# Performance work log

Hardware: AMD Instinct MI355X
Metric: run time of the kernel (lower is better)

## Reference

```python
import functools
import jax, jax.numpy as jnp
from jax import lax
import numpy as np

D_MODEL = 2048
BATCH = 2
SEQ = 4096
DEPTH = 1
DEC_BATCH = 32
DEC_SEQ = 4
PAST_LEN = 8192
PAGE_SIZE = 128

D_MIX = D_MODEL
D_RNN = D_MIX // 2
LRU_BLOCKS = 8
LRU_BW = D_RNN // LRU_BLOCKS
CONV_W = 4
LRU_C = 8.0
HEAD_DIM = 128
N_Q_HEADS = (D_MIX - D_RNN) // HEAD_DIM
N_KV_HEADS = 4
GQA_GROUP = N_Q_HEADS // N_KV_HEADS
IDX_HEADS = 8
IDX_DIM = 64
TOPK_MAX = 256
Q_BLOCK = 128
D_FF = 5504
LN_EPS = 1e-5
ALPHA = (2.0 * DEPTH) ** 0.25
BETA = (8.0 * DEPTH) ** -0.25
ATTN_SCALE = HEAD_DIM ** -0.5
IDX_SCALE = IDX_DIM ** -0.5
IDX_W_SCALE = IDX_HEADS ** -0.5
SPLIT_SIZES = (D_RNN, D_RNN, N_Q_HEADS * HEAD_DIM, N_KV_HEADS * HEAD_DIM,
               N_KV_HEADS * HEAD_DIM, IDX_HEADS * IDX_DIM, IDX_DIM, IDX_HEADS)
D_IN = sum(SPLIT_SIZES)
SPLIT_POINTS = tuple(int(s) for s in np.cumsum(SPLIT_SIZES)[:-1])


def layer_norm(x, g, b):
    xf = x.astype(jnp.float32)
    mu = jnp.mean(xf, axis=-1, keepdims=True)
    var = jnp.mean(jnp.square(xf - mu), axis=-1, keepdims=True)
    return ((xf - mu) * lax.rsqrt(var + LN_EPS) * g + b).astype(x.dtype)


def swiglu(x, w_gu, w_down):
    gate, up = jnp.split(x @ w_gu, 2, axis=-1)
    return (jax.nn.silu(gate) * up) @ w_down


def causal_conv(x, buf, w, b):
    T = x.shape[1]
    xp = jnp.concatenate([buf.astype(x.dtype), x], axis=1)
    out = b + w[0] * xp[:, 0:T]
    for j in range(1, CONV_W):
        out = out + w[j] * xp[:, j:j + T]
    return out, xp[:, -(CONV_W - 1):]


def rg_lru(xc, h0, w_a, b_a, w_i, b_i, lam):
    B, T, _ = xc.shape
    xb = xc.reshape(B, T, LRU_BLOCKS, LRU_BW)
    r = jax.nn.sigmoid((jnp.einsum('btnc,ncd->btnd', xb, w_a).reshape(B, T, D_RNN) + b_a).astype(jnp.float32))
    i = jax.nn.sigmoid((jnp.einsum('btnc,ncd->btnd', xb, w_i).reshape(B, T, D_RNN) + b_i).astype(jnp.float32))
    log_a = -LRU_C * r * jax.nn.softplus(-lam.astype(jnp.float32))
    a = jnp.exp(log_a)
    u = jnp.sqrt(-jnp.expm1(2.0 * log_a)) * i * xc.astype(jnp.float32)
    u = u.at[:, 0].add(a[:, 0] * h0.astype(jnp.float32))

    def combine(left, right):
        return (left[0] * right[0], right[0] * left[1] + right[1])

    _, h = lax.associative_scan(combine, (a, u), axis=1)
    return h, h[:, -1]


def indexer_scores(qi, wi, ki):
    s = jax.nn.relu(jnp.einsum('bqhd,bld->bqhl', qi, ki).astype(jnp.float32) * IDX_SCALE)
    return jnp.einsum('bqhl,bqh->bql', s, wi.astype(jnp.float32) * IDX_W_SCALE)


def attend_selected(q, kg, vg, valid):
    B, Q = q.shape[:2]
    qg = q.reshape(B, Q, N_KV_HEADS, GQA_GROUP, HEAD_DIM)
    logits = jnp.einsum('bqngd,bqsnd->bqngs', qg, kg).astype(jnp.float32) * ATTN_SCALE
    logits = jnp.where(valid[:, :, None, None, :], logits, -jnp.inf)
    p = jax.nn.softmax(logits, axis=-1).astype(vg.dtype)
    o = jnp.einsum('bqngs,bqsnd->bqngd', p, vg)
    return o.reshape(B, Q, N_Q_HEADS * HEAD_DIM)


def select_and_attend(q, scores, admissible, t_pos, topk, gather):
    scores = jnp.where(admissible[None], scores, -jnp.inf)
    _, idx = lax.top_k(scores, topk)
    valid = idx <= t_pos[None, :, None]
    kg, vg = gather(idx)
    return attend_selected(q, kg, vg, valid)


def prompt_sparse_attention(q, k, v, qi, ki, wi):
    B, S = q.shape[:2]
    topk = min(TOPK_MAX, S // 4)
    n_blk = S // Q_BLOCK
    key_pos = jnp.arange(S)

    def to_blocks(a):
        return jnp.moveaxis(a.reshape((B, n_blk, Q_BLOCK) + a.shape[2:]), 1, 0)

    def gather(idx):
        take = jax.vmap(lambda rows, ii: rows[ii])
        return take(k, idx), take(v, idx)

    def one_block(args):
        qb, qib, wib, blk = args
        t = blk * Q_BLOCK + jnp.arange(Q_BLOCK)
        scores = indexer_scores(qib, wib, ki)
        admissible = key_pos[None, :] <= t[:, None]
        return select_and_attend(qb, scores, admissible, t, topk, gather)

    out = lax.map(one_block, (to_blocks(q), to_blocks(qi), to_blocks(wi), jnp.arange(n_blk)))
    return jnp.moveaxis(out, 0, 1).reshape(B, S, N_Q_HEADS * HEAD_DIM)


def sample_sparse_attention(q, k, v, qi, ki, wi, cache_k, cache_v, cache_k_idx, page_table):
    B, T = q.shape[:2]
    n_past = page_table.shape[1] * PAGE_SIZE
    L = n_past + T
    topk = min(TOPK_MAX, L // 4)
    past_ki = cache_k_idx[page_table].reshape(B, n_past, IDX_DIM)
    keys_idx = jnp.concatenate([past_ki, ki.astype(past_ki.dtype)], axis=1)
    t = n_past + jnp.arange(T)
    scores = indexer_scores(qi, wi, keys_idx)
    admissible = jnp.arange(L)[None, :] <= t[:, None]

    def gather(idx):
        in_past = idx < n_past
        pidx = jnp.minimum(idx, n_past - 1)
        phys = jax.vmap(lambda pt, ii: pt[ii])(page_table, pidx // PAGE_SIZE)
        off = pidx % PAGE_SIZE
        nidx = jnp.clip(idx - n_past, 0, T - 1)
        take = jax.vmap(lambda rows, ii: rows[ii])

        def pick(pool, new):
            past_rows = pool[phys, off]
            new_rows = take(new, nidx).astype(past_rows.dtype)
            return jnp.where(in_past[..., None, None], past_rows, new_rows)

        return pick(cache_k, k), pick(cache_v, v)

    return select_and_attend(q, scores, admissible, t, topk, gather)


def decoder_layer(x, attn_fn, conv_buf, h0, ln1_g, ln1_b, ffn1_w_gu, ffn1_w_down, w_in,
                  conv_w, conv_b, lru_w_a, lru_b_a, lru_w_i, lru_b_i, lru_lambda, w_out,
                  ln2_g, ln2_b, ffn2_w_gu, ffn2_w_down, ln3_g, ln3_b):
    B, T, _ = x.shape
    x = layer_norm(ALPHA * x + 0.5 * swiglu(x, ffn1_w_gu, ffn1_w_down), ln1_g, ln1_b)
    xr, gr, q, k, v, qi, ki, wi = jnp.split(x @ w_in, SPLIT_POINTS, axis=-1)
    xc, conv_state = causal_conv(xr, conv_buf, conv_w, conv_b)
    h, h_last = rg_lru(xc, h0, lru_w_a, lru_b_a, lru_w_i, lru_b_i, lru_lambda)
    rnn_out = h.astype(x.dtype) * jax.nn.gelu(gr)
    q = q.reshape(B, T, N_Q_HEADS, HEAD_DIM)
    k = k.reshape(B, T, N_KV_HEADS, HEAD_DIM)
    v = v.reshape(B, T, N_KV_HEADS, HEAD_DIM)
    qi = qi.reshape(B, T, IDX_HEADS, IDX_DIM)
    attn_out = attn_fn(q, k, v, qi, ki, wi)
    mix = jnp.concatenate([rnn_out, attn_out.astype(x.dtype)], axis=-1) @ w_out
    x = layer_norm(ALPHA * x + mix, ln2_g, ln2_b)
    x = layer_norm(ALPHA * x + 0.5 * swiglu(x, ffn2_w_gu, ffn2_w_down), ln3_g, ln3_b)
    return x, k, v, ki, conv_state, h_last


def setup_inputs(seed: int = 0) -> dict:
    key = jax.random.key(seed)
    ks = jax.random.split(key, 32)
    n_pages = PAST_LEN // PAGE_SIZE
    n_used = DEC_BATCH * n_pages
    n_pool = n_used + n_used // 4

    def nrm(k, shape, scale):
        return jax.random.normal(k, shape, jnp.float32) * scale

    u = jax.random.uniform(ks[19], (DEPTH, D_RNN), jnp.float32, minval=0.9, maxval=0.999)
    s = u ** (1.0 / LRU_C)
    return {
        'x_prompt': nrm(ks[0], (BATCH, SEQ, D_MODEL), 1.0),
        'x_sample': nrm(ks[1], (DEC_BATCH, DEC_SEQ, D_MODEL), 1.0),
        'cache_k': nrm(ks[2], (DEPTH, n_pool, PAGE_SIZE, N_KV_HEADS, HEAD_DIM), 1.0),
        'cache_v': nrm(ks[3], (DEPTH, n_pool, PAGE_SIZE, N_KV_HEADS, HEAD_DIM), 1.0),
        'cache_k_idx': nrm(ks[4], (DEPTH, n_pool, PAGE_SIZE, IDX_DIM), 1.0),
        'state_conv': nrm(ks[5], (DEPTH, DEC_BATCH, CONV_W - 1, D_RNN), 1.0),
        'state_rnn': nrm(ks[6], (DEPTH, DEC_BATCH, D_RNN), 0.5),
        'page_table': jax.random.permutation(ks[7], n_pool)[:n_used].reshape(DEC_BATCH, n_pages).astype(jnp.int32),
        'ln1_g': 1.0 + nrm(ks[8], (DEPTH, D_MODEL), 0.01),
        'ln1_b': nrm(ks[9], (DEPTH, D_MODEL), 0.01),
        'ffn1_w_gu': nrm(ks[10], (DEPTH, D_MODEL, 2 * D_FF), D_MODEL ** -0.5),
        'ffn1_w_down': nrm(ks[11], (DEPTH, D_FF, D_MODEL), BETA * D_FF ** -0.5),
        'w_in': nrm(ks[12], (DEPTH, D_MODEL, D_IN), D_MODEL ** -0.5),
        'conv_w': nrm(ks[13], (DEPTH, CONV_W, D_RNN), CONV_W ** -0.5),
        'conv_b': nrm(ks[14], (DEPTH, D_RNN), 0.01),
        'lru_w_a': nrm(ks[15], (DEPTH, LRU_BLOCKS, LRU_BW, LRU_BW), LRU_BW ** -0.5),
        'lru_b_a': nrm(ks[16], (DEPTH, D_RNN), 0.01),
        'lru_w_i': nrm(ks[17], (DEPTH, LRU_BLOCKS, LRU_BW, LRU_BW), LRU_BW ** -0.5),
        'lru_b_i': nrm(ks[18], (DEPTH, D_RNN), 0.01),
        'lru_lambda': jnp.log(s) - jnp.log1p(-s),
        'w_out': nrm(ks[20], (DEPTH, D_MIX, D_MODEL), BETA * D_MIX ** -0.5),
        'ln2_g': 1.0 + nrm(ks[21], (DEPTH, D_MODEL), 0.01),
        'ln2_b': nrm(ks[22], (DEPTH, D_MODEL), 0.01),
        'ffn2_w_gu': nrm(ks[23], (DEPTH, D_MODEL, 2 * D_FF), D_MODEL ** -0.5),
        'ffn2_w_down': nrm(ks[24], (DEPTH, D_FF, D_MODEL), BETA * D_FF ** -0.5),
        'ln3_g': 1.0 + nrm(ks[25], (DEPTH, D_MODEL), 0.01),
        'ln3_b': nrm(ks[26], (DEPTH, D_MODEL), 0.01),
    }


def reference(x_prompt, x_sample, cache_k, cache_v, cache_k_idx, state_conv, state_rnn, page_table,
              ln1_g, ln1_b, ffn1_w_gu, ffn1_w_down, w_in, conv_w, conv_b, lru_w_a, lru_b_a,
              lru_w_i, lru_b_i, lru_lambda, w_out, ln2_g, ln2_b, ffn2_w_gu, ffn2_w_down, ln3_g, ln3_b):
    B = x_prompt.shape[0]
    y_p, y_s = x_prompt, x_sample
    kp_l, vp_l, kip_l, cp_l, hp_l = [], [], [], [], []
    ks_l, vs_l, kis_l, cs_l, hs_l = [], [], [], [], []
    for l in range(DEPTH):
        lw = dict(ln1_g=ln1_g[l], ln1_b=ln1_b[l], ffn1_w_gu=ffn1_w_gu[l], ffn1_w_down=ffn1_w_down[l],
                  w_in=w_in[l], conv_w=conv_w[l], conv_b=conv_b[l], lru_w_a=lru_w_a[l],
                  lru_b_a=lru_b_a[l], lru_w_i=lru_w_i[l], lru_b_i=lru_b_i[l],
                  lru_lambda=lru_lambda[l], w_out=w_out[l], ln2_g=ln2_g[l], ln2_b=ln2_b[l],
                  ffn2_w_gu=ffn2_w_gu[l], ffn2_w_down=ffn2_w_down[l], ln3_g=ln3_g[l], ln3_b=ln3_b[l])
        y_p, kp, vp, kip, cp, hp = decoder_layer(
            y_p, prompt_sparse_attention,
            jnp.zeros((B, CONV_W - 1, D_RNN), y_p.dtype), jnp.zeros((B, D_RNN), jnp.float32), **lw)
        sample_attn = functools.partial(sample_sparse_attention, cache_k=cache_k[l], cache_v=cache_v[l],
                                        cache_k_idx=cache_k_idx[l], page_table=page_table)
        y_s, ksm, vsm, kism, csm, hsm = decoder_layer(y_s, sample_attn, state_conv[l], state_rnn[l], **lw)
        kp_l.append(kp); vp_l.append(vp); kip_l.append(kip); cp_l.append(cp); hp_l.append(hp)
        ks_l.append(ksm); vs_l.append(vsm); kis_l.append(kism); cs_l.append(csm); hs_l.append(hsm)
    return (y_p, y_s,
            jnp.stack(kp_l), jnp.stack(vp_l), jnp.stack(kip_l), jnp.stack(cp_l), jnp.stack(hp_l),
            jnp.stack(ks_l), jnp.stack(vs_l), jnp.stack(kis_l), jnp.stack(cs_l), jnp.stack(hs_l))
```

## Files before the change

### kernel.hip

```cpp
#include <hip/hip_runtime.h>
#include <stdint.h>

namespace pg8 {
#define PG8_LAS __attribute__((address_space(3)))
typedef unsigned short bf16_t;
typedef short bf16x8 __attribute__((ext_vector_type(8)));
typedef float f32x4 __attribute__((ext_vector_type(4)));
typedef unsigned u32x4 __attribute__((ext_vector_type(4)));
constexpr int BM = 256, BK = 64, HALF = 128, HTB = HALF * BK * 2  , STAGE_BYTES = 8 * HTB, NXCD = 8, WGM = 8;

__host__ __device__ __forceinline__ int lds_byte(int r, int c) { const int st = (r >> 4) * 2 + (c >> 5), rr = r & 15, cc = c & 31, ob = rr * 64 + cc * 2; return st * 1024 + (ob ^ (((ob >> 9) & 1) << 5)); }
__host__ __device__ __forceinline__ void stage_rc(int b, int& R, int& C) { const int st = b / 1024, sb = b % 1024, swz = sb ^ (((sb >> 9) & 1) << 5); R = (st >> 1) * 16 + swz / 64; C = (st & 1) * 32 + (swz % 64) / 2; }
__host__ __device__ __forceinline__ int perm32(int rho) { const int n = rho >> 4, i = rho & 15; return 8 * (i >> 2) + 4 * n + (i & 3); }

struct Unit { int pm, pn, k0, nt, aux; };
struct Gemm { const bf16_t* A; const bf16_t* Bt; int M, N, K; };

struct StaticOrder {
    int nM, nN, nwg, G, c, ntk;
    __host__ __device__ __forceinline__ void init(int M, int N, int G_, int c_, int K_ = 0) { nM = M / BM; nN = N / BM; nwg = nM * nN; G = G_; c = c_; ntk = K_ / BK; }
    __host__ __device__ __forceinline__ bool next(int i, Unit& u) const {
        const long L = (long)i * G + c; if (L >= nwg) return false;
        int wgid = (int)L; { const int q = nwg / NXCD, r = nwg % NXCD, xcd = wgid % NXCD, off = wgid / NXCD; wgid = (xcd < r ? xcd * (q + 1) : r * (q + 1) + (xcd - r) * q) + off; }
        const int nig = WGM * nN, gid = wgid / nig, fm = gid * WGM, gsz = (nM - fm) < WGM ? (nM - fm) : WGM;
// ... 237 lines not shown
constexpr size_t WS_KIL = WS_KIH + al256((size_t)MPAD * 64 * 2);
constexpr size_t WS_ZEND = WS_KIL + al256((size_t)MPAD * 64 * 2);
constexpr size_t WS_CATB = WS_ZEND;
constexpr size_t WS_HL = WS_CATB + al256((size_t)MPAD * D * 2);
constexpr size_t WS_PP = WS_HL + al256((size_t)MT * DRNN * 4);
constexpr size_t WS_GI = WS_PP + al256((size_t)MT * DRNN * 4);
constexpr size_t WS_SCP = WS_GI + al256((size_t)MT * DRNN * 4);
constexpr size_t WS_SCS = WS_SCP + al256((size_t)MP * SEQ * 4);
constexpr size_t WS_SEL = WS_SCS + al256((size_t)MS * SCS_LD * 4);
constexpr size_t WS_NSEL = WS_SEL + al256((size_t)MT * TOPK * 4);
constexpr size_t WS_SUMA = WS_NSEL + al256((size_t)MT * 4);
constexpr size_t WS_SUMH = WS_SUMA + al256((size_t)130 * DRNN * 4);
constexpr size_t WS_WAT = WS_SUMH + al256((size_t)130 * DRNN * 4);
constexpr size_t WS_WIT = WS_WAT + al256((size_t)8 * 128 * 128 * 2);
constexpr size_t WS_BM = WS_WIT + al256((size_t)8 * 128 * 128 * 2);
constexpr size_t WS_QB = WS_BM + al256((size_t)MP * 64 * 8);
constexpr size_t WS_KB = WS_QB + al256((size_t)MPAD * 1024 * 2);
constexpr size_t WS_VB = WS_KB + al256((size_t)MPAD * 512 * 2);
constexpr size_t WS_END = WS_VB + al256((size_t)MPAD * 512 * 2);
constexpr size_t WS_PS = WS_END;
constexpr size_t WS_END2 = WS_PS + al256((size_t)21 * MS * D * 4);
constexpr size_t WS_ST = WS_END2;
constexpr size_t WS_END3 = WS_ST + al256((size_t)2 * MP * 2 * 4);
constexpr size_t WS_CTR = WS_CTL + 32768;

constexpr int NWAVES = 8, NTHREADS = 512;
#ifndef REP_6
#define REP_6 1
#endif
#ifndef MID_DUP
#define MID_DUP 0
#endif
#ifndef REP_G
#define REP_G 1
#endif
#ifndef REP_T
#define REP_T 1
#endif
#ifndef REP_5
#define REP_5 2
#endif
constexpr int LDS_STAGE = 131072, LDS_MISC = 134144, LDS_BYTES = 135168;

struct Params {
    const float* in[27];
    float* out;
    unsigned char* ws;
    int ph_lo, ph_hi, li, pad_;
};

__device__ __forceinline__ unsigned cvt_pk_bf16(float lo, float hi) { unsigned r; asm volatile("v_cvt_pk_bf16_f32 %0, %1, %2" : "=v"(r) : "v"(lo), "v"(hi)); return r; }
__device__ __forceinline__ int fresh_tid() { int t = threadIdx.x; asm volatile("" : "+v"(t)); return t; }
__device__ __forceinline__ float sigmoidf_(float x) { return 1.0f / (1.0f + expf(-x)); }
__device__ __forceinline__ float gelu_tanh(float x) { return 0.5f * x * (1.0f + tanhf(0.7978845608028654f * (x + 0.044715f * x * x * x))); }
__device__ __forceinline__ bf16_t f2bf(float f) { return (bf16_t)(cvt_pk_bf16(f, 0.f) & 0xffffu); }

struct EpiSwiGLU {
    static constexpr bool PERM = true, AFTER_DRAIN = false;
    bf16_t* H;
    __device__ __forceinline__ void operator()(const f32x4 (&acc)[2][2][4][2], const pg8::Unit& u, int wr, int wc, int fr, int fq) const {
        const int row0 = u.pm * 256 + wr * 64 + fr, col0 = u.pn * 128 + wc * 32 + 8 * fq;
#pragma unroll
        for (int ai = 0; ai < 2; ++ai)
#pragma unroll
            for (int m = 0; m < 4; ++m) {
                bf16_t* rowp = H + (size_t)(row0 + ai * 128 + m * 16) * DFF + col0;
                float h[8];
#pragma unroll
                for (int n = 0; n < 2; ++n)
#pragma unroll
                    for (int j = 0; j < 4; ++j) {
                        const float g = acc[ai][0][m][n][j], up = acc[ai][1][m][n][j];
                        const float sg = __builtin_amdgcn_rcpf(1.0f + __builtin_amdgcn_exp2f(-1.4426950408889634f * g));
                        h[n * 4 + j] = g * sg * up;
                    }
                u32x4 w; w.x = cvt_pk_bf16(h[0], h[1]); w.y = cvt_pk_bf16(h[2], h[3]); w.z = cvt_pk_bf16(h[4], h[5]); w.w = cvt_pk_bf16(h[6], h[7]);
                *(u32x4*)rowp = w;
            }
    }
};
struct EpiResid {
    static constexpr bool PERM = false, AFTER_DRAIN = false;
    const float* Xp; const float* Xs; float* T; float s;
    __device__ __forceinline__ void operator()(const f32x4 (&acc)[2][2][4][2], const pg8::Unit& u, int wr, int wc, int fr, int fq) const {
        const int row0 = u.pm * 256 + wr * 64 + fr, col0 = u.pn * 256 + wc * 32 + 4 * fq;
#pragma unroll
        for (int ai = 0; ai < 2; ++ai)
#pragma unroll
            for (int m = 0; m < 4; ++m) {
                const int row = row0 + ai * 128 + m * 16;
                if (row < MT) {
                    const float* xr = (row < MP) ? Xp + (size_t)row * D + col0 : Xs + (size_t)(row - MP) * D + col0;
                    float* tr = T + (size_t)row * D + col0;
#pragma unroll
                    for (int bj = 0; bj < 2; ++bj)
#pragma unroll
                        for (int n = 0; n < 2; ++n) { const f32x4 xv = *(const f32x4*)(xr + bj * 128 + n * 16); *(f32x4*)(tr + bj * 128 + n * 16) = xv * ALPHA + acc[ai][bj][m][n] * s; }
                }
            }
    }
};
struct EpiF32 {
    static constexpr bool PERM = false, AFTER_DRAIN = false;
    float* C; int ldc;
    __device__ __forceinline__ void operator()(const f32x4 (&acc)[2][2][4][2], const pg8::Unit& u, int wr, int wc, int fr, int fq) const {
        const int row0 = u.pm * 256 + wr * 64 + fr, col0 = u.pn * 256 + wc * 32 + 4 * fq;
#pragma unroll
// ... 173 lines not shown
        } else {
            const size_t ro = (size_t)(row - MP) * D + lane * 4;
#pragma unroll
            for (int i = 0; i < 8; ++i) v[i] = (f32x4){0.f, 0.f, 0.f, 0.f};
#pragma unroll 1
            for (int pz = 0; pz < npiece; ++pz) {
                const float* sp = PS + (size_t)pz * MS * D + ro;
#pragma unroll
                for (int i = 0; i < 8; ++i) v[i] += *(const f32x4*)(sp + 256 * i);
            }
#pragma unroll
            for (int i = 0; i < 8; ++i) v[i] = *(const f32x4*)(Xs + ro + 256 * i) * ALPHA + v[i] * sres;
        }
#pragma unroll
        for (int i = 0; i < 8; ++i) s += (v[i][0] + v[i][1]) + (v[i][2] + v[i][3]);
#pragma unroll
        for (int o = 32; o >= 1; o >>= 1) s += __shfl_xor(s, o);
        const float mean = s * (1.0f / D);
        float q = 0.f;
#pragma unroll
        for (int i = 0; i < 8; ++i) { const f32x4 d = v[i] - mean; q += (d[0] * d[0] + d[1] * d[1]) + (d[2] * d[2] + d[3] * d[3]); }
#pragma unroll
        for (int o = 32; o >= 1; o >>= 1) q += __shfl_xor(q, o);
        const float rstd = rsqrtf(q * (1.0f / D) + LN_EPS);
        if (ST && row < MP && lane == 0) { ST[2 * row] = mean; ST[2 * row + 1] = rstd; }
        const float* gq = g; const float* bq = b; asm volatile("" : "+s"(gq), "+s"(bq));
#pragma unroll
        for (int i = 0; i < 8; ++i) {
            const f32x4 o = (v[i] - mean) * rstd * *(const f32x4*)(gq + lane * 4 + 256 * i) + *(const f32x4*)(bq + lane * 4 + 256 * i);
            if (Xo && (ST == nullptr || row >= MP)) *(f32x4*)(Xo + (size_t)row * D + lane * 4 + 256 * i) = o;
            if (Xb) { u32x2 w; w.x = cvt_pk_bf16(o[0], o[1]); w.y = cvt_pk_bf16(o[2], o[3]); *(u32x2*)(Xb + (size_t)row * D + lane * 4 + 256 * i) = w; }
        }
    }
}

typedef short bf16x8 __attribute__((ext_vector_type(8)));
typedef float f32x16 __attribute__((ext_vector_type(16)));
__device__ __forceinline__ int crow(int reg, int h) { return (reg & 3) + 8 * (reg >> 2) + 4 * h; }
constexpr int LRU_CH = 64, LRU_NCHUNK = MT / LRU_CH  , LRU_PCHUNK = MP / LRU_CH  , LRU_CPB = SEQ / LRU_CH  ;
constexpr int L_XCF = 0, L_XCB = 32768, L_AA = 50176, L_UU = 82944, XCB_PITCH = 272;
__device__ __forceinline__ void lru_local_unit(const Params& p, PG8_LAS unsigned char* lds, int u) {
    const int tid = fresh_tid(), lane = tid & 63, wave = tid >> 6;
    unsigned char* ws = p.ws;
    const float* XR = (const float*)(ws + WS_XR);
    const float* state_conv = p.in[5]; const float* state_rnn = p.in[6];
    const float* cw = p.in[13]; const float* cb = p.in[14];
    const float* ba = p.in[16]; const float* bi = p.in[18]; const float* lam = p.in[19];
    const bf16_t* WAt = (const bf16_t*)(ws + WS_WAT); const bf16_t* WIt = (const bf16_t*)(ws + WS_WIT);
    float* HL = (float*)(ws + WS_HL); float* PP = (float*)(ws + WS_PP); float* SUMA = (float*)(ws + WS_SUMA); float* SUMH = (float*)(ws + WS_SUMH);
    float* out = p.out;
    PG8_LAS float* XCF = (PG8_LAS float*)(lds + L_XCF); PG8_LAS float* AA = (PG8_LAS float*)(lds + L_AA); PG8_LAS float* UU = (PG8_LAS float*)(lds + L_UU);
    {
        const int ck = u >> 3, nb = u & 7;
        {
            const int c = tid & 127, rg = tid >> 7, ch = nb * 128 + c;
            const float w0 = cw[ch], w1 = cw[DRNN + ch], w2 = cw[2 * DRNN + ch], w3 = cw[3 * DRNN + ch], cbv = cb[ch];
            if (ck < LRU_PCHUNK) {
                const int b = ck / LRU_CPB, t0 = (ck % LRU_CPB) * LRU_CH + rg * 16;
                const float* zc = XR + (size_t)(b * SEQ) * DRNN + ch;
                float x0 = (t0 - 3 >= 0) ? zc[(size_t)(t0 - 3) * DRNN] : 0.f, x1 = (t0 - 2 >= 0) ? zc[(size_t)(t0 - 2) * DRNN] : 0.f, x2 = (t0 - 1 >= 0) ? zc[(size_t)(t0 - 1) * DRNN] : 0.f;
#pragma unroll
                for (int i = 0; i < 16; ++i) {
                    const int t = t0 + i, lr = rg * 16 + i;
                    const float x3 = zc[(size_t)t * DRNN];
                    const float xc = cbv + w0 * x0 + w1 * x1 + w2 * x2 + w3 * x3;
                    XCF[lr * 128 + c] = xc;
                    *(PG8_LAS bf16_t*)(lds + L_XCB + lr * XCB_PITCH + c * 2) = f2bf(xc);
                    if (t >= SEQ - 3) out[O_CP + (size_t)(b * 3 + (t - (SEQ - 3))) * DRNN + ch] = x3;
                    x0 = x1; x1 = x2; x2 = x3;
                }
            } else {
#pragma unroll
                for (int i = 0; i < 16; ++i) {
                    const int lr = rg * 16 + i, rs = (ck - LRU_PCHUNK) * LRU_CH + lr, bs = rs >> 2, tt = rs & 3;
                    float xv[4];
#pragma unroll
                    for (int j = 0; j < 4; ++j) { const int pp = tt + j; xv[j] = (pp < 3) ? state_conv[(size_t)(bs * 3 + pp) * DRNN + ch] : XR[(size_t)(MP + bs * DS + pp - 3) * DRNN + ch]; }
                    const float xc = cbv + w0 * xv[0] + w1 * xv[1] + w2 * xv[2] + w3 * xv[3];
                    XCF[lr * 128 + c] = xc;
                    *(PG8_LAS bf16_t*)(lds + L_XCB + lr * XCB_PITCH + c * 2) = f2bf(xc);
                    if (tt >= 1) out[O_CS + (size_t)(bs * 3 + (tt - 1)) * DRNN + ch] = xv[3];
                }
            }
        }
        __syncthreads();
        {
            const int mt = wave >> 2, nt = wave & 3, r = lane & 31, kh = lane >> 5;
            f32x16 acc_a, acc_i;
#pragma unroll
            for (int i = 0; i < 16; ++i) { acc_a[i] = 0.f; acc_i[i] = 0.f; }
            const bf16_t* wa = WAt + (size_t)nb * 16384 + (size_t)(nt * 32 + r) * 128 + kh * 8;
            const bf16_t* wi = WIt + (size_t)nb * 16384 + (size_t)(nt * 32 + r) * 128 + kh * 8;
#pragma unroll
            for (int ks = 0; ks < 8; ++ks) {
                const bf16x8 af = *(const PG8_LAS bf16x8*)(lds + L_XCB + (mt * 32 + r) * XCB_PITCH + (ks * 16 + kh * 8) * 2);
                const bf16x8 bfa = *(const bf16x8*)(wa + ks * 16);
                const bf16x8 bfi = *(const bf16x8*)(wi + ks * 16);
                acc_a = __builtin_amdgcn_mfma_f32_32x32x16_bf16(af, bfa, acc_a, 0, 0, 0);
                acc_i = __builtin_amdgcn_mfma_f32_32x32x16_bf16(af, bfi, acc_i, 0, 0, 0);
            }
            const int col = nt * 32 + r, ch = nb * 128 + col, hh = lane >> 5;
            const float l = lam[ch], sp = (-l > 20.f) ? -l : log1pf(expf(-l)), bac = ba[ch], bic = bi[ch];
#pragma unroll
            for (int i = 0; i < 16; ++i) {
                const int lr = mt * 32 + crow(i, hh);
                const float xc = XCF[lr * 128 + col];
                const float rg = __builtin_amdgcn_rcpf(1.0f + __builtin_amdgcn_exp2f(-1.4426950408889634f * (acc_a[i] + bac)));
                const float ig = __builtin_amdgcn_rcpf(1.0f + __builtin_amdgcn_exp2f(-1.4426950408889634f * (acc_i[i] + bic)));
                const float log_a = -8.0f * rg * sp, x = 2.0f * log_a;
                float om;
                if (x > -0.25f) { float q = 1.0f / 720.0f; q = q * x + 1.0f / 120.0f; q = q * x + 1.0f / 24.0f; q = q * x + 1.0f / 6.0f; q = q * x + 0.5f; q = q * x + 1.0f; om = -x * q; }
                else om = -expm1f(x);
                AA[lr * 128 + col] = __builtin_amdgcn_exp2f(1.4426950408889634f * log_a);
                UU[lr * 128 + col] = __builtin_amdgcn_sqrtf(om) * ig * xc;
            }
        }
        __syncthreads();
        {
            const int c = tid & 127, sg = tid >> 7, ch = nb * 128 + c;
            PG8_LAS float* SEG = (PG8_LAS float*)(lds + L_XCF);
            float hv[16], pv[16];
            float h = 0.f, P = 1.f;
            const bool prompt = ck < LRU_PCHUNK;
#pragma unroll
            for (int i = 0; i < 16; ++i) {
                const int lr = sg * 16 + i;
                const float a = AA[lr * 128 + c], uu = UU[lr * 128 + c];
                if (!prompt && (i & 3) == 0) { h = state_rnn[(size_t)(((ck - LRU_PCHUNK) * LRU_CH + lr) >> 2) * DRNN + ch]; P = 0.f; }
                h = a * h + uu; P *= a;
                hv[i] = h; pv[i] = P;
            }
            SEG[(sg * 128 + c) * 2] = P; SEG[(sg * 128 + c) * 2 + 1] = h;
            __syncthreads();
            float cin = 0.f, pin = 1.f;
            if (prompt) {
#pragma unroll
                for (int s2 = 0; s2 < 3; ++s2) if (s2 < sg) { const float ps = SEG[(s2 * 128 + c) * 2], hs = SEG[(s2 * 128 + c) * 2 + 1]; cin = ps * cin + hs; pin *= ps; }
            }
#pragma unroll
            for (int i = 0; i < 16; ++i) {
                const int lr = sg * 16 + i;
                const size_t g = (size_t)(ck * LRU_CH + lr) * DRNN + ch;
                const float hf = prompt ? hv[i] + pv[i] * cin : hv[i];
                HL[g] = hf; PP[g] = prompt ? pv[i] * pin : 0.f;
                if (!prompt && (i & 3) == 3) out[O_HS + (size_t)(((ck - LRU_PCHUNK) * LRU_CH + lr) >> 2) * DRNN + ch] = hf;
            }
            if (sg == 3) { SUMA[(size_t)ck * DRNN + ch] = prompt ? pv[15] * pin : 0.f; SUMH[(size_t)ck * DRNN + ch] = prompt ? hv[15] + pv[15] * cin : 0.f; }
        }
        __syncthreads();
    }
}
__device__ __forceinline__ void lru_fixup_unit(const Params& p, int ck) {
    const int tid = fresh_tid(), ch = tid * 2;
    unsigned char* ws = p.ws;
    const float* GG = (const float*)(ws + WS_GG);
// ... 171 lines not shown
        if (cnt == TOPK) { exact = true; break; }
    }
    const unsigned T = prefix;
    unsigned cg = 0u, ce = 0u;
#pragma unroll
    for (int j = 0; j < NC; ++j) { cg += (v[j] > T) ? 1u : 0u; ce += (v[j] == T) ? 1u : 0u; }
    const int wg_ = wave_sum_small<5>(cg), we_ = wave_sum_small<5>(ce);
    __syncthreads();
    if (lane == 0) { red[16 + wave] = wg_; red[24 + wave] = we_; }
    __syncthreads();
    int tot_gt = 0, eq_before = 0, gt_before = 0;
#pragma unroll
    for (int w = 0; w < 8; ++w) { const int g = red[16 + w], e = red[24 + w]; tot_gt += g; if (w < wave) { gt_before += g; eq_before += e; } }
    const int need = exact ? (1 << 30) : TOPK - tot_gt;
    int base_sel = gt_before + (eq_before < need ? eq_before : need), base_eq = eq_before;
    int ln = lane; asm volatile("" : "+v"(ln));
#pragma unroll
    for (int j = 0; j < NC; ++j) {
        const bool gt = v[j] > T, eq = v[j] == T;
        const unsigned long long eqm = __ballot(eq);
        const bool s = gt || (eq && (base_eq + mbcnt64(eqm)) < need);
        const unsigned long long sm = __ballot(s);
        if (s) sel[base_sel + mbcnt64(sm)] = (wave * NC + j) * 64 + ln;
        base_eq += __popcll(eqm); base_sel += __popcll(sm);
    }
    __syncthreads();
}
__device__ __forceinline__ void idx_sample_score_unit(const Params& p, int bs, int pg8) {
    const int tid_ = fresh_tid(), lane = tid_ & 63, wave = __builtin_amdgcn_readfirstlane(tid_ >> 6), r = lane & 31, kh = lane >> 5;
    unsigned char* ws = p.ws;
    const float* QI = (const float*)(ws + WS_QI); const float* WI = (const float*)(ws + WS_WI); float* SCS = (float*)(ws + WS_SCS);
    const bf16_t* KIH = (const bf16_t*)(ws + WS_KIH); const bf16_t* KIL = (const bf16_t*)(ws + WS_KIL);
    const float* cache_ki = p.in[4]; const int* page_table = (const int*)p.in[7];
    IdxQ q; idx_load_q(q, QI, WI, MP + bs * DS, lane);
    const int pg = pg8 * 8 + wave, phys = page_table[bs * NPAGES + pg];
    const float* pbase = cache_ki + (size_t)phys * PAGE * IDD + (size_t)r * IDD + kh * 8;
    float* out0 = SCS + (size_t)(bs * DS + 2 * kh) * SCS_LD;
    IdxRaw raw; idx_load_raw(raw, pbase);
    IdxKey k;
#pragma unroll
    for (int tt = 0; tt < 4; ++tt) {
        idx_cvt_key(raw, k);
        if (tt < 3) idx_load_raw(raw, pbase + (size_t)(tt + 1) * 32 * IDD);
        float s[2]; idx_tile(q, k, s);
        const int col = pg * PAGE + tt * 32 + r;
        out0[col] = s[0]; out0[SCS_LD + col] = s[1];
    }
    if (pg8 == 0 && wave == 0) {
        const size_t kr = (size_t)(MP + bs * DS + (r & 3)) * IDD + kh * 8;
        idx_load_keyb(k, KIH + kr, KIL + kr);
        float s[2]; idx_tile(q, k, s);
        if (r < DS) { out0[NPAST + r] = s[0]; out0[SCS_LD + NPAST + r] = s[1]; }
    }
}
__device__ __forceinline__ void idx_prompt_unit(const Params& p, PG8_LAS unsigned char* lds, int s, int mode = 1) {
    const int tid_ = fresh_tid(), lane = tid_ & 63, wave = __builtin_amdgcn_readfirstlane(tid_ >> 6), r = lane & 31, kh = lane >> 5;
    unsigned char* ws = p.ws;
    const float* QI = (const float*)(ws + WS_QI); const float* WI = (const float*)(ws + WS_WI); unsigned long long* BM = (unsigned long long*)(ws + WS_BM);
    const bf16_t* KIH = (const bf16_t*)(ws + WS_KIH); const bf16_t* KIL = (const bf16_t*)(ws + WS_KIL);
    PG8_LAS float* sc = (PG8_LAS float*)lds;
    const int b = s & 1, q0 = (s >> 1) * 8, grow0 = b * SEQ + q0, ntile = (q0 + 8 + 31) >> 5;
    IdxQ qa, qb; idx_load_q(qa, QI, WI, grow0, lane); idx_load_q(qb, QI, WI, grow0 + 4, lane);
    const size_t kbase = (size_t)(b * SEQ + r) * IDD + kh * 8;
    IdxKey kn;
    if (wave < ntile) idx_load_keyb(kn, KIH + kbase + (size_t)wave * 32 * IDD, KIL + kbase + (size_t)wave * 32 * IDD);
    for (int t = wave; t < ntile; t += NWAVES) {
        const IdxKey k = kn;
        if (t + NWAVES < ntile) idx_load_keyb(kn, KIH + kbase + (size_t)(t + NWAVES) * 32 * IDD, KIL + kbase + (size_t)(t + NWAVES) * 32 * IDD);
        float sa[2], sb[2]; idx_tile(qa, k, sa); idx_tile(qb, k, sb);
        const int col = t * 32 + r;
        sc[(2 * kh) * SCP_LD + col] = sa[0]; sc[(2 * kh + 1) * SCP_LD + col] = sa[1];
        sc[(4 + 2 * kh) * SCP_LD + col] = sb[0]; sc[(5 + 2 * kh) * SCP_LD + col] = sb[1];
    }
    __syncthreads();
    if (mode == 1) select_row<64>(sc + wave * SCP_LD, q0 + wave + 1, lane, BM + (size_t)(grow0 + wave) * 64);
    if (mode == 2) select_row<64>(sc + wave * SCP_LD, q0 + wave + 1, lane, (unsigned long long*)(ws + WS_SEL) + (size_t)(grow0 + wave) * 64);
    if (mode == 3) select_row<64, 24>(sc + wave * SCP_LD, q0 + wave + 1, lane, (unsigned long long*)(ws + WS_SEL) + (size_t)(grow0 + wave) * 64);
}
__device__ __forceinline__ unsigned wq_next(unsigned* ctr, PG8_LAS unsigned char* lds) {
    volatile PG8_LAS unsigned* slot = (volatile PG8_LAS unsigned*)(lds + LDS_MISC + 64);
    __syncthreads();
    if (threadIdx.x == 0) *slot = atomicAdd(ctr, 1u);
    __syncthreads();
    return *slot;
}

constexpr int G_SC = 0, G_SEL = 32800, G_RED = 33824, G_QS = 34304, G_PS = 38400, G_KP = 46592, G_VP = 48640, G_OP = 50688;
__device__ __forceinline__ void sample_row_unit(const Params& p, PG8_LAS unsigned char* lds, int rs) {
    const int tid = fresh_tid(), lane = tid & 63, wave = tid >> 6;
    unsigned char* ws = p.ws;
    const bf16_t* QB = (const bf16_t*)(ws + WS_QB); const float* SCS = (const float*)(ws + WS_SCS);
    const float* cache_k = p.in[2]; const float* cache_v = p.in[3]; const int* page_table = (const int*)p.in[7];
    bf16_t* CATB = (bf16_t*)(ws + WS_CATB); float* PS = (float*)(ws + WS_PS);
    const int row = MP + rs, b = rs / DS, n = NPAST + (rs % DS) + 1;
    PG8_LAS float* sc = (PG8_LAS float*)(lds + G_SC);
    PG8_LAS int* sel = (PG8_LAS int*)(lds + G_SEL);
    PG8_LAS float* qs = (PG8_LAS float*)(lds + G_QS);
    PG8_LAS float* ps = (PG8_LAS float*)(lds + G_PS);
    PG8_LAS unsigned long long* kps = (PG8_LAS unsigned long long*)(lds + G_KP);
    PG8_LAS unsigned long long* vps = (PG8_LAS unsigned long long*)(lds + G_VP);
    PG8_LAS float* op = (PG8_LAS float*)(lds + G_OP);
    for (int e = tid; e < SCS_LDL; e += NTHREADS) sc[e] = SCS[(size_t)rs * SCS_LD + e];
    { const bf16_t* z = QB + (size_t)row * 1024; qs[tid] = __uint_as_float((unsigned)z[tid] << 16); qs[tid + 512] = __uint_as_float((unsigned)z[tid + 512] << 16); }
    __syncthreads();
    select_row_wg(sc, n, sel, (volatile PG8_LAS int*)(lds + G_RED));
    if (tid < TOPK) {
        const int idx = sel[tid];
        const float* kp; const float* vp;
        if (idx < NPAST) { const size_t prow = (size_t)page_table[b * NPAGES + idx / PAGE] * PAGE + (idx % PAGE); kp = cache_k + prow * 512; vp = cache_v + prow * 512; }
        else { const size_t zr = (size_t)(b * DS + idx - NPAST); kp = p.out + O_KS + zr * 512; vp = p.out + O_VS + zr * 512; }
        kps[tid] = (unsigned long long)kp; vps[tid] = (unsigned long long)vp;
    }
    __syncthreads();
    {
        const int j = tid & 255, hg = tid >> 8;
        const float* kp = (const float*)kps[j] + hg * 256;
#pragma unroll
        for (int n2 = 0; n2 < 2; ++n2) {
            float d0 = 0.f, d1 = 0.f;
            const PG8_LAS float* q0 = qs + (4 * hg + 2 * n2) * HD; const PG8_LAS float* q1 = q0 + HD;
#pragma unroll 8
            for (int d = 0; d < HD; d += 4) {
                const f32x4 k4 = *(const f32x4*)(kp + n2 * HD + d);
                d0 += q0[d] * k4[0] + q0[d + 1] * k4[1] + q0[d + 2] * k4[2] + q0[d + 3] * k4[3];
                d1 += q1[d] * k4[0] + q1[d + 1] * k4[1] + q1[d + 2] * k4[2] + q1[d + 3] * k4[3];
            }
            ps[(4 * hg + 2 * n2) * TOPK + j] = d0 * ATTN_SCALE; ps[(4 * hg + 2 * n2 + 1) * TOPK + j] = d1 * ATTN_SCALE;
        }
    }
    __syncthreads();
    {
        float v[4]; float m = -INFINITY;
#pragma unroll
        for (int i = 0; i < 4; ++i) { v[i] = ps[wave * TOPK + lane + 64 * i]; m = fmaxf(m, v[i]); }
#pragma unroll
        for (int o = 32; o >= 1; o >>= 1) m = fmaxf(m, __shfl_xor(m, o));
        float sum = 0.f;
#pragma unroll
        for (int i = 0; i < 4; ++i) { v[i] = expf(v[i] - m); sum += v[i]; }
#pragma unroll
        for (int o = 32; o >= 1; o >>= 1) sum += __shfl_xor(sum, o);
        const float inv = 1.0f / sum;
#pragma unroll
        for (int i = 0; i < 4; ++i) ps[wave * TOPK + lane + 64 * i] = v[i] * inv;
    }
    __syncthreads();
    {
        const int o4 = tid & 255, kq = tid >> 8, hq = o4 >> 5, d = (o4 & 31) * 4, nkv = hq >> 1;
        f32x4 acc = (f32x4){0.f, 0.f, 0.f, 0.f};
#pragma unroll 8
        for (int j = kq * 128; j < kq * 128 + 128; ++j) acc += *(const f32x4*)((const float*)vps[j] + nkv * HD + d) * ps[hq * TOPK + j];
        if (kq == 1) *(PG8_LAS f32x4*)(op + o4 * 4) = acc;
        __syncthreads();
        if (kq == 0) {
            acc += *(const PG8_LAS f32x4*)(op + o4 * 4);
            u32x2 w; w.x = cvt_pk_bf16(acc[0], acc[1]); w.y = cvt_pk_bf16(acc[2], acc[3]);
            *(u32x2*)(CATB + (size_t)row * D + 1024 + o4 * 4) = w;
        }
    }
    __syncthreads();
// ... 71 lines not shown
                for (int dt = 0; dt < 4; ++dt)
#pragma unroll
                    for (int i = 0; i < 16; ++i) O[dt][i] *= alpha;
            }
            bf16x8 pf[2][2];
#pragma unroll
            for (int sx = 0; sx < 2; ++sx) {
                u32x4 w0, w1;
                w0.x = cvt_pk_bf16(s0[8 * sx], s0[8 * sx + 1]); w0.y = cvt_pk_bf16(s0[8 * sx + 2], s0[8 * sx + 3]); w0.z = cvt_pk_bf16(s0[8 * sx + 4], s0[8 * sx + 5]); w0.w = cvt_pk_bf16(s0[8 * sx + 6], s0[8 * sx + 7]);
                w1.x = cvt_pk_bf16(s1[8 * sx], s1[8 * sx + 1]); w1.y = cvt_pk_bf16(s1[8 * sx + 2], s1[8 * sx + 3]); w1.z = cvt_pk_bf16(s1[8 * sx + 4], s1[8 * sx + 5]); w1.w = cvt_pk_bf16(s1[8 * sx + 6], s1[8 * sx + 7]);
                pf[0][sx] = __builtin_bit_cast(bf16x8, w0); pf[1][sx] = __builtin_bit_cast(bf16x8, w1);
            }
#pragma unroll
            for (int st = 0; st < 2; ++st)
#pragma unroll
                for (int sx = 0; sx < 2; ++sx)
#pragma unroll
                    for (int dt = 0; dt < 4; ++dt) {
                        PG8_LAS unsigned char* a = vb + vlane_off + (st * 32 + 16 * sx) * A_VP + dt * 64;
                        const s16x4 vlo = __builtin_amdgcn_ds_read_tr16_b64_v4i16((PG8_LAS s16x4*)a);
                        const s16x4 vhi = __builtin_amdgcn_ds_read_tr16_b64_v4i16((PG8_LAS s16x4*)(a + 8 * A_VP));
                        const bf16x8 vf = __builtin_shufflevector(vlo, vhi, 0, 1, 2, 3, 4, 5, 6, 7);
                        O[dt] = __builtin_amdgcn_mfma_f32_32x32x16_bf16(vf, pf[st][sx], O[dt], 0, 0, 0);
                    }
        }
        if (more) A_LSTORE(buf ^ 1);
        __syncthreads();
        mw = mw_next;
    }
#undef A_GLOAD
#undef A_LSTORE
    const float inv = 1.0f / xhalf_sum(l);
    bf16_t* orow = CATB + qrow * D + 1024 + head * HD;
#pragma unroll
    for (int dt = 0; dt < 4; ++dt)
#pragma unroll
        for (int a = 0; a < 4; ++a) {
            u32x2 w; w.x = cvt_pk_bf16(O[dt][4 * a] * inv, O[dt][4 * a + 1] * inv); w.y = cvt_pk_bf16(O[dt][4 * a + 2] * inv, O[dt][4 * a + 3] * inv);
            *(u32x2*)(orow + 32 * dt + 8 * a + 4 * kh) = w;
        }
}
__device__ __forceinline__ void attn_phase(const Params& p, PG8_LAS unsigned char* lds, int ctr_off = 0) {
    const int G = gridDim.x;
    for (int u = blockIdx.x; u < 256; u += G) { const int qb = 31 - (u >> 3), bn = u & 7; attn_dense_unit(p, lds, bn >> 2, bn & 3, qb); }
    unsigned* ctr = (unsigned*)(p.ws + WS_CTR) + ctr_off;
    for (;;) {
        const unsigned idx = wq_next(ctr, lds);
        if (idx >= (unsigned)(MS + LRU_NCHUNK)) break;
        if (idx < (unsigned)MS) sample_row_unit(p, lds, (int)idx); else lru_fixup_unit(p, (int)idx - MS);
    }
}
__device__ __forceinline__ void mid1_phase(const Params& p, PG8_LAS unsigned char* lds) {
    unsigned* ctr = (unsigned*)(p.ws + WS_CTR) + 64;
    constexpr unsigned NA = DB * 8, NB_ = MP / 8, NC_ = LRU_NCHUNK * 8;
    for (;;) {
        const unsigned idx = wq_next(ctr, lds);
        constexpr unsigned XA_ = (MID_DUP == 1) ? NA : 0u, XB_ = (MID_DUP >= 6) ? NB_ : 0u, XC_ = (MID_DUP == 3) ? NC_ : 0u;
        if (idx >= NA + XA_ + NB_ + XB_ + NC_ + XC_) break;
        if (idx < NA + XA_) { const unsigned u = idx % NA; idx_sample_score_unit(p, (int)(u >> 3), (int)(u & 7)); }
        else if (idx < NA + XA_ + NB_) idx_prompt_unit(p, lds, (int)(NB_ - 1 - (idx - NA - XA_)));
        else if (idx < NA + XA_ + NB_ + XB_) idx_prompt_unit(p, lds, (int)(NB_ - 1 - (idx - NA - XA_ - NB_)), MID_DUP == 6 ? 2 : (MID_DUP == 7 ? 3 : 0));
        else lru_local_unit(p, lds, (int)((idx - NA - XA_ - NB_ - XB_) % NC_));
    }
}

__device__ __forceinline__ void prep_phase(const Params& p, PG8_LAS unsigned char* lds) {
    unsigned char* ws = p.ws;
    bf16_t* Wgu1 = (bf16_t*)(ws + WS_WGU1); bf16_t* Wd1 = (bf16_t*)(ws + WS_WD1); bf16_t* Win = (bf16_t*)(ws + WS_WIN); bf16_t* Wout = (bf16_t*)(ws + WS_WOUT);
    bf16_t* Wgu2 = (bf16_t*)(ws + WS_WGU2); bf16_t* Wd2 = (bf16_t*)(ws + WS_WD2); bf16_t* XB = (bf16_t*)(ws + WS_XB);
    PG8_LAS float* tile = (PG8_LAS float*)lds;
    const int wid = blockIdx.x, nw = gridDim.x;
    transpose_cvt<1>(p.in[10], D, 2 * DFF, 2 * DFF, Wgu1, tile, wid, nw);
    cvt_x(p.in[0], p.in[1], XB);
    for (int n = 0; n < 8; ++n) { transpose_cvt<0>(p.in[15] + n * 16384, 128, 128, 128, (bf16_t*)(ws + WS_WAT) + n * 16384, tile, wid, nw); transpose_cvt<0>(p.in[17] + n * 16384, 128, 128, 128, (bf16_t*)(ws + WS_WIT) + n * 16384, tile, wid, nw); }
    (void)Wd1; (void)Win; (void)Wout; (void)Wgu2; (void)Wd2;
}
__device__ __forceinline__ void tail_cvt(const Params& p, PG8_LAS unsigned char* lds, int which, int nunits) {
    const int G = gridDim.x, c = blockIdx.x, full = nunits / G, rem = nunits - full * G;
    if (rem != 0 && c < rem) return;
    const int wid = (rem == 0) ? c : c - rem, nw = (rem == 0) ? G : G - rem;
    unsigned char* ws = p.ws; PG8_LAS float* tile = (PG8_LAS float*)lds;
    __syncthreads();
    if (which == 0) {
        transpose_cvt<0>(p.in[11], DFF, D, D, (bf16_t*)(ws + WS_WD1), tile, wid, nw);
        transpose_cvt<0>(p.in[12], D, DIN, DINP, (bf16_t*)(ws + WS_WIN), tile, wid, nw);
        transpose_cvt<0>(p.in[20], D, D, D, (bf16_t*)(ws + WS_WOUT), tile, wid, nw);
    } else if (which == 1) transpose_cvt<1>(p.in[23], D, 2 * DFF, 2 * DFF, (bf16_t*)(ws + WS_WGU2), tile, wid, nw);
    else transpose_cvt<0>(p.in[24], DFF, D, D, (bf16_t*)(ws + WS_WD2), tile, wid, nw);
}

__global__ void __launch_bounds__(NTHREADS, 2) mk_fwd(Params p) {
    extern __shared__ __attribute__((aligned(16))) unsigned char lds_raw[];
    PG8_LAS unsigned char* lds = (PG8_LAS unsigned char*)lds_raw;
    unsigned char* ws = p.ws;
    const int lo = p.ph_lo, hi = p.ph_hi;
    const int G = gridDim.x;
    if (threadIdx.x < 4) ((volatile PG8_LAS unsigned*)(lds + LDS_MISC))[threadIdx.x] = 0u;
    __syncthreads();
    XcdBarrier bar = xcd_barrier_post((unsigned*)(ws + WS_CTL) + (size_t)p.li * XCD_BAR_WORDS, (volatile LAS unsigned*)(lds + LDS_MISC));
#define SEAM(k) do { if (lo <= (k) && (k) + 1 < hi) xcd_barrier(bar); } while (0)
    bf16_t* Wgu1 = (bf16_t*)(ws + WS_WGU1); bf16_t* Wd1 = (bf16_t*)(ws + WS_WD1); bf16_t* Win = (bf16_t*)(ws + WS_WIN); bf16_t* Wout = (bf16_t*)(ws + WS_WOUT);
    bf16_t* Wgu2 = (bf16_t*)(ws + WS_WGU2); bf16_t* Wd2 = (bf16_t*)(ws + WS_WD2);
    bf16_t* XB = (bf16_t*)(ws + WS_XB); bf16_t* H = (bf16_t*)(ws + WS_H); float* T = (float*)(ws + WS_T); float* X1 = (float*)(ws + WS_X1); float* X2 = (float*)(ws + WS_X2);
    bf16_t* CATB = (bf16_t*)(ws + WS_CATB); float* PS = (float*)(ws + WS_PS); float* ST1 = (float*)(ws + WS_ST); float* ST2 = ST1 + 2 * MP;
#define IN(k) (lo <= (k) && (k) < hi)
    if (IN(0)) prep_phase(p, lds);
    SEAM(0);
    if (IN(1)) {
        pg8::Gemm g{XB, Wgu1, MPAD, 2 * DFF, D}; pg8::StaticOrder S; S.init(MPAD, 2 * DFF, G, (int)blockIdx.x, D);
        EpiSwiGLU E{H};
        pg8::gemm_phase<EpiSwiGLU, pg8::StaticOrder, true, true>(lds, g, S, E);
        tail_cvt(p, lds, 0, (MPAD / 256) * (2 * DFF / 256));
// ... 72 lines not shown
```

Before: 1.796 ms.

## Fuse sample indexer scoring with top-k selection; prefetch LRU gate weights; faster GELU

Per-batch sample indexer scoring now happens in one work unit that keeps scores in LDS and runs a per-wave radix top-k selection, writing selected indices to workspace. The sample attention row then reads those indices instead of reloading scores and selecting workgroup-wide. This removes the global score round trip and the serial per-row selection inside attention, but scoring work is coarser (one unit per batch instead of eight). The LRU unit also preloads its gate weight fragments and per-channel params before the conv stage, overlapping global loads with conv work at the cost of registers. GELU-tanh is rewritten as a sigmoid using exp2 and a fast reciprocal.

```diff
diff --git a/kernel.hip b/kernel.hip
--- a/kernel.hip
+++ b/kernel.hip
@@ -313,7 +313,7 @@
 __device__ __forceinline__ unsigned cvt_pk_bf16(float lo, float hi) { unsigned r; asm volatile("v_cvt_pk_bf16_f32 %0, %1, %2" : "=v"(r) : "v"(lo), "v"(hi)); return r; }
 __device__ __forceinline__ int fresh_tid() { int t = threadIdx.x; asm volatile("" : "+v"(t)); return t; }
 __device__ __forceinline__ float sigmoidf_(float x) { return 1.0f / (1.0f + expf(-x)); }
-__device__ __forceinline__ float gelu_tanh(float x) { return 0.5f * x * (1.0f + tanhf(0.7978845608028654f * (x + 0.044715f * x * x * x))); }
+__device__ __forceinline__ float gelu_tanh(float x) { const float a = -2.3022081985f * (x + 0.044715f * x * x * x); return x * __builtin_amdgcn_rcpf(1.0f + __builtin_amdgcn_exp2f(a)); }
 __device__ __forceinline__ bf16_t f2bf(float f) { return (bf16_t)(cvt_pk_bf16(f, 0.f) & 0xffffu); }
 
 struct EpiSwiGLU {
@@ -593,6 +593,16 @@
     PG8_LAS float* XCF = (PG8_LAS float*)(lds + L_XCF); PG8_LAS float* AA = (PG8_LAS float*)(lds + L_AA); PG8_LAS float* UU = (PG8_LAS float*)(lds + L_UU);
     {
         const int ck = u >> 3, nb = u & 7;
+        const int mt = wave >> 2, nt = wave & 3, r = lane & 31, kh = lane >> 5;
+        bf16x8 bfa[8], bfi[8];
+        {
+            const bf16_t* wa = WAt + (size_t)nb * 16384 + (size_t)(nt * 32 + r) * 128 + kh * 8;
+            const bf16_t* wi = WIt + (size_t)nb * 16384 + (size_t)(nt * 32 + r) * 128 + kh * 8;
+#pragma unroll
+            for (int ks = 0; ks < 8; ++ks) { bfa[ks] = *(const bf16x8*)(wa + ks * 16); bfi[ks] = *(const bf16x8*)(wi + ks * 16); }
+        }
+        const int col_e = nt * 32 + r, ch_e = nb * 128 + col_e;
+        const float lam_e = lam[ch_e], bac = ba[ch_e], bic = bi[ch_e];
         {
             const int c = tid & 127, rg = tid >> 7, ch = nb * 128 + c;
             const float w0 = cw[ch], w1 = cw[DRNN + ch], w2 = cw[2 * DRNN + ch], w3 = cw[3 * DRNN + ch], cbv = cb[ch];
@@ -626,22 +636,17 @@
         }
         __syncthreads();
         {
-            const int mt = wave >> 2, nt = wave & 3, r = lane & 31, kh = lane >> 5;
             f32x16 acc_a, acc_i;
 #pragma unroll
             for (int i = 0; i < 16; ++i) { acc_a[i] = 0.f; acc_i[i] = 0.f; }
-            const bf16_t* wa = WAt + (size_t)nb * 16384 + (size_t)(nt * 32 + r) * 128 + kh * 8;
-            const bf16_t* wi = WIt + (size_t)nb * 16384 + (size_t)(nt * 32 + r) * 128 + kh * 8;
 #pragma unroll
             for (int ks = 0; ks < 8; ++ks) {
                 const bf16x8 af = *(const PG8_LAS bf16x8*)(lds + L_XCB + (mt * 32 + r) * XCB_PITCH + (ks * 16 + kh * 8) * 2);
-                const bf16x8 bfa = *(const bf16x8*)(wa + ks * 16);
-                const bf16x8 bfi = *(const bf16x8*)(wi + ks * 16);
-                acc_a = __builtin_amdgcn_mfma_f32_32x32x16_bf16(af, bfa, acc_a, 0, 0, 0);
-                acc_i = __builtin_amdgcn_mfma_f32_32x32x16_bf16(af, bfi, acc_i, 0, 0, 0);
-            }
-            const int col = nt * 32 + r, ch = nb * 128 + col, hh = lane >> 5;
-            const float l = lam[ch], sp = (-l > 20.f) ? -l : log1pf(expf(-l)), bac = ba[ch], bic = bi[ch];
+                acc_a = __builtin_amdgcn_mfma_f32_32x32x16_bf16(af, bfa[ks], acc_a, 0, 0, 0);
+                acc_i = __builtin_amdgcn_mfma_f32_32x32x16_bf16(af, bfi[ks], acc_i, 0, 0, 0);
+            }
+            const int col = col_e, hh = lane >> 5;
+            const float l = lam_e, sp = (-l > 20.f) ? -l : log1pf(expf(-l));
 #pragma unroll
             for (int i = 0; i < 16; ++i) {
                 const int lr = mt * 32 + crow(i, hh);
@@ -919,6 +924,74 @@
         float s[2]; idx_tile(q, k, s);
         if (r < DS) { out0[NPAST + r] = s[0]; out0[SCS_LD + NPAST + r] = s[1]; }
     }
+}
+
+__device__ __forceinline__ void select_row_list(const PG8_LAS float* sc, int n, int lane, int* sel) {
+    constexpr int NJ = 136, NG = 17;
+    unsigned v[NJ];
+    const int nj = __builtin_amdgcn_readfirstlane((n + 63) >> 6), ng = (nj + 7) >> 3;
+    const PG8_LAS float* pl = sc + lane;
+#pragma unroll
+    for (int j = 0; j < NJ; ++j) { const unsigned k = fkey(pl[j * 64]); v[j] = (lane < n - j * 64) ? k : 0u; }
+    unsigned prefix = 0u; bool exact = false;
+    for (int bit = 31; bit >= 0; --bit) {
+        const unsigned cand = prefix | (1u << bit);
+        int cnt = 0;
+#pragma unroll
+        for (int g = 0; g < NG; ++g) if (g < ng) cnt += count8_ge(v[g * 8], v[g * 8 + 1], v[g * 8 + 2], v[g * 8 + 3], v[g * 8 + 4], v[g * 8 + 5], v[g * 8 + 6], v[g * 8 + 7], cand);
+        if (cnt >= TOPK) prefix = cand;
+        if (cnt == TOPK) { exact = true; break; }
+    }
+    const unsigned T = prefix; int need = 1 << 30;
+    if (!exact) {
+        int cgt = 0;
+#pragma unroll
+        for (int j = 0; j < NJ; ++j) if (j < nj) cgt += __popcll(__ballot(v[j] > T));
+        need = TOPK - cgt;
+    }
+    int base_eq = 0, base_sel = 0;
+    int ln = lane; asm volatile("" : "+v"(ln));
+#pragma unroll
+    for (int j = 0; j < NJ; ++j) if (j < nj) {
+        const bool gt = v[j] > T, eq = v[j] == T;
+        const unsigned long long eqm = __ballot(eq);
+        const bool s = gt || (eq && (base_eq + mbcnt64(eqm)) < need);
+        const unsigned long long sm = __ballot(s);
+        if (s) sel[base_sel + mbcnt64(sm)] = j * 64 + ln;
+        base_eq += __popcll(eqm); base_sel += __popcll(sm);
+    }
+}
+__device__ __forceinline__ void idx_sample_batch_unit(const Params& p, PG8_LAS unsigned char* lds, int bs) {
+    const int tid_ = fresh_tid(), lane = tid_ & 63, wave = __builtin_amdgcn_readfirstlane(tid_ >> 6), r = lane & 31, kh = lane >> 5;
+    unsigned char* ws = p.ws;
+    const float* QI = (const float*)(ws + WS_QI); const float* WI = (const float*)(ws + WS_WI); int* SEL = (int*)(ws + WS_SEL);
+    const bf16_t* KIH = (const bf16_t*)(ws + WS_KIH); const bf16_t* KIL = (const bf16_t*)(ws + WS_KIL);
+    const float* cache_ki = p.in[4]; const int* page_table = (const int*)p.in[7];
+    PG8_LAS float* sc = (PG8_LAS float*)lds;
+    IdxQ q; idx_load_q(q, QI, WI, MP + bs * DS, lane);
+    IdxRaw raw; IdxKey k;
+    for (int pg = wave; pg < NPAGES; pg += NWAVES) {
+        const int phys = page_table[bs * NPAGES + pg];
+        const float* pbase = cache_ki + (size_t)phys * PAGE * IDD + (size_t)r * IDD + kh * 8;
+        idx_load_raw(raw, pbase);
+#pragma unroll
+        for (int tt = 0; tt < 4; ++tt) {
+            idx_cvt_key(raw, k);
+            if (tt < 3) idx_load_raw(raw, pbase + (size_t)(tt + 1) * 32 * IDD);
+            float s2[2]; idx_tile(q, k, s2);
+            const int col = pg * PAGE + tt * 32 + r;
+            sc[(2 * kh) * SCS_LDL + col] = s2[0]; sc[(2 * kh + 1) * SCS_LDL + col] = s2[1];
+        }
+    }
+    if (wave == 0) {
+        const size_t kr = (size_t)(MP + bs * DS + (r & 3)) * IDD + kh * 8;
+        idx_load_keyb(k, KIH + kr, KIL + kr);
+        float s2[2]; idx_tile(q, k, s2);
+        if (r < DS) { sc[(2 * kh) * SCS_LDL + NPAST + r] = s2[0]; sc[(2 * kh + 1) * SCS_LDL + NPAST + r] = s2[1]; }
+    }
+    __syncthreads();
+    if (wave < DS) select_row_list(sc + wave * SCS_LDL, NPAST + wave + 1, lane, SEL + (size_t)(bs * DS + wave) * TOPK);
+    __syncthreads();
 }
 __device__ __forceinline__ void idx_prompt_unit(const Params& p, PG8_LAS unsigned char* lds, int s, int mode = 1) {
     const int tid_ = fresh_tid(), lane = tid_ & 63, wave = __builtin_amdgcn_readfirstlane(tid_ >> 6), r = lane & 31, kh = lane >> 5;
@@ -967,12 +1040,11 @@
     PG8_LAS unsigned long long* kps = (PG8_LAS unsigned long long*)(lds + G_KP);
     PG8_LAS unsigned long long* vps = (PG8_LAS unsigned long long*)(lds + G_VP);
     PG8_LAS float* op = (PG8_LAS float*)(lds + G_OP);
-    for (int e = tid; e < SCS_LDL; e += NTHREADS) sc[e] = SCS[(size_t)rs * SCS_LD + e];
     { const bf16_t* z = QB + (size_t)row * 1024; qs[tid] = __uint_as_float((unsigned)z[tid] << 16); qs[tid + 512] = __uint_as_float((unsigned)z[tid + 512] << 16); }
     __syncthreads();
-    select_row_wg(sc, n, sel, (volatile PG8_LAS int*)(lds + G_RED));
+    (void)sc; (void)SCS; (void)n; (void)sel;
     if (tid < TOPK) {
-        const int idx = sel[tid];
+        const int idx = ((const int*)(ws + WS_SEL))[(size_t)rs * TOPK + tid];
         const float* kp; const float* vp;
         if (idx < NPAST) { const size_t prow = (size_t)page_table[b * NPAGES + idx / PAGE] * PAGE + (idx % PAGE); kp = cache_k + prow * 512; vp = cache_v + prow * 512; }
         else { const size_t zr = (size_t)(b * DS + idx - NPAST); kp = p.out + O_KS + zr * 512; vp = p.out + O_VS + zr * 512; }
@@ -1150,12 +1222,12 @@
 }
 __device__ __forceinline__ void mid1_phase(const Params& p, PG8_LAS unsigned char* lds) {
     unsigned* ctr = (unsigned*)(p.ws + WS_CTR) + 64;
-    constexpr unsigned NA = DB * 8, NB_ = MP / 8, NC_ = LRU_NCHUNK * 8;
+    constexpr unsigned NA = DB, NB_ = MP / 8, NC_ = LRU_NCHUNK * 8;
     for (;;) {
         const unsigned idx = wq_next(ctr, lds);
         constexpr unsigned XA_ = (MID_DUP == 1) ? NA : 0u, XB_ = (MID_DUP >= 6) ? NB_ : 0u, XC_ = (MID_DUP == 3) ? NC_ : 0u;
         if (idx >= NA + XA_ + NB_ + XB_ + NC_ + XC_) break;
-        if (idx < NA + XA_) { const unsigned u = idx % NA; idx_sample_score_unit(p, (int)(u >> 3), (int)(u & 7)); }
+        if (idx < NA + XA_) { const unsigned u = idx % NA; idx_sample_batch_unit(p, lds, (int)u); }
         else if (idx < NA + XA_ + NB_) idx_prompt_unit(p, lds, (int)(NB_ - 1 - (idx - NA - XA_)));
         else if (idx < NA + XA_ + NB_ + XB_) idx_prompt_unit(p, lds, (int)(NB_ - 1 - (idx - NA - XA_ - NB_)), MID_DUP == 6 ? 2 : (MID_DUP == 7 ? 3 : 0));
         else lru_local_unit(p, lds, (int)((idx - NA - XA_ - NB_ - XB_) % NC_));
```

Result: no change. 1.789 ms (-0.4%).
